# Optimization experiments

Hardware: AMD Instinct MI355X
Metric: run time of the kernel (lower is better)

The kernel has to match this reference:

```python
import jax
import jax.numpy as jnp
from jax import lax
import numpy as np

D_MODEL = 1024
BATCH = 4
SEQ = 8192
DEPTH = 2

CTX_LEN = 256
GRID_W = 64
MIX_WIDTH = D_MODEL
ATTN_HEAD_DIM = 64
ATTN_HEADS = MIX_WIDTH // (2 * ATTN_HEAD_DIM)
ATTN_KV_HEADS = ATTN_HEADS // 4
ATTN_GROUP = ATTN_HEADS // ATTN_KV_HEADS
ATTN_WIDTH = ATTN_HEADS * ATTN_HEAD_DIM
KV_WIDTH = ATTN_KV_HEADS * ATTN_HEAD_DIM
WINDOW = 128
BLOCK = 128
ROPE_BASE = 10000.0
RET_HEADS = 4
RET_WIDTH = MIX_WIDTH - ATTN_WIDTH
RET_V_DIM = RET_WIDTH // RET_HEADS
RET_QK_DIM = RET_V_DIM // 2
RET_QK_WIDTH = RET_HEADS * RET_QK_DIM
CHUNK = 128
IN_WIDTH = ATTN_WIDTH + 2 * KV_WIDTH + 2 * RET_QK_WIDTH + 2 * RET_WIDTH
D_FF = 256 * ((8 * D_MODEL // 3 + 255) // 256)
FFN_RESIDUAL = 0.5
N_MOD = 9
RMS_EPS = 1e-6
GN_EPS = 1e-5
NEG_INF = -1e30


def rmsnorm(x, g):
    xf = x.astype(jnp.float32)
    y = xf * lax.rsqrt(jnp.mean(xf * xf, axis=-1, keepdims=True) + RMS_EPS)
    return (y * g.astype(jnp.float32)).astype(x.dtype)


def rotate(x, ang):
    f = ang.shape[-1]
    cs = jnp.cos(ang)[:, None, :].astype(x.dtype)
    sn = jnp.sin(ang)[:, None, :].astype(x.dtype)
    x1, x2 = x[..., :f], x[..., f:]
    return jnp.concatenate([x1 * cs - x2 * sn, x2 * cs + x1 * sn], axis=-1)


def axial_rope_angles(n_tokens):
    rows = n_tokens // GRID_W
    row = jnp.repeat(jnp.arange(rows, dtype=jnp.float32), GRID_W)
    col = jnp.tile(jnp.arange(GRID_W, dtype=jnp.float32), rows)
    nf = ATTN_HEAD_DIM // 4
    inv = ROPE_BASE ** (-jnp.arange(nf, dtype=jnp.float32) / nf)
    return row[:, None] * inv, col[:, None] * inv


def apply_axial(x, ang_row, ang_col):
    half = ATTN_HEAD_DIM // 2
    return jnp.concatenate([rotate(x[..., :half], ang_row), rotate(x[..., half:], ang_col)], axis=-1)


def retention_angles(n_tokens):
    t = jnp.arange(n_tokens, dtype=jnp.float32)
    inv = ROPE_BASE ** (-jnp.linspace(0.0, 1.0, RET_QK_DIM // 2, dtype=jnp.float32))
    return t[:, None] * inv


def swiglu_sublayer(h, shift, scale, gate, g_pre, g_post, wi, wo):
    u = rmsnorm(h, g_pre) * (1 + scale) + shift
    a, b = jnp.split(u @ wi, 2, axis=-1)
    y = (jax.nn.silu(a) * b) @ wo
    return h + FFN_RESIDUAL * gate * rmsnorm(y, g_post)


def project(u, w):
    b, t = u.shape[:2]
    sizes = [ATTN_WIDTH, KV_WIDTH, KV_WIDTH, RET_QK_WIDTH, RET_QK_WIDTH, RET_WIDTH, RET_WIDTH]
    qa, ka, va, qr, kr, vr, gr = jnp.split(u @ w, [int(o) for o in np.cumsum(sizes)[:-1]], axis=-1)
    qa = qa.reshape(b, t, ATTN_HEADS, ATTN_HEAD_DIM)
    ka = ka.reshape(b, t, ATTN_KV_HEADS, ATTN_HEAD_DIM)
    va = va.reshape(b, t, ATTN_KV_HEADS, ATTN_HEAD_DIM)
    qr = qr.reshape(b, t, RET_HEADS, RET_QK_DIM)
    kr = kr.reshape(b, t, RET_HEADS, RET_QK_DIM) * (RET_QK_DIM ** -0.5)
    vr = vr.reshape(b, t, RET_HEADS, RET_V_DIM)
    return qa, ka, va, qr, kr, vr, gr


def window_attention(q, k, v, k_ctx, v_ctx, sink):
    b, s = q.shape[:2]
    nb = s // BLOCK
    qb = q.reshape(b, nb, BLOCK, ATTN_KV_HEADS, ATTN_GROUP, ATTN_HEAD_DIM)

    def band(t):
        tp = jnp.pad(t, ((0, 0), (BLOCK, BLOCK), (0, 0), (0, 0)))
        tp = tp.reshape(b, nb + 2, BLOCK, ATTN_KV_HEADS, ATTN_HEAD_DIM)
        return jnp.concatenate([tp[:, :-2], tp[:, 1:-1], tp[:, 2:]], axis=2)

    kb, vb = band(k), band(v)
    qpos = jnp.arange(nb)[:, None] * BLOCK + jnp.arange(BLOCK)[None, :]
    kpos = (jnp.arange(nb)[:, None] - 1) * BLOCK + jnp.arange(3 * BLOCK)[None, :]
    rel = kpos[:, None, :] - qpos[:, :, None]
    valid = (jnp.abs(rel) <= WINDOW) & (kpos[:, None, :] >= 0) & (kpos[:, None, :] < s)
    scale = ATTN_HEAD_DIM ** -0.5
    s_loc = jnp.einsum('bnqkgd,bnskd->bnkgqs', qb, kb).astype(jnp.float32) * scale
    s_loc = jnp.where(valid[None, :, None, None], s_loc, NEG_INF)
    s_ctx = jnp.einsum('bnqkgd,blkd->bnkgql', qb, k_ctx).astype(jnp.float32) * scale
    sk = sink.astype(jnp.float32).reshape(ATTN_KV_HEADS, ATTN_GROUP)[None, None, :, :, None, None]
    m = jnp.maximum(jnp.maximum(s_loc.max(-1, keepdims=True), s_ctx.max(-1, keepdims=True)), sk)
    e_loc = jnp.exp(s_loc - m)
    e_ctx = jnp.exp(s_ctx - m)
    denom = e_loc.sum(-1, keepdims=True) + e_ctx.sum(-1, keepdims=True) + jnp.exp(sk - m)
    out = (jnp.einsum('bnkgqs,bnskd->bnqkgd', (e_loc / denom).astype(v.dtype), vb)
           + jnp.einsum('bnkgql,blkd->bnqkgd', (e_ctx / denom).astype(v.dtype), v_ctx))
    return out.reshape(b, s, ATTN_WIDTH)


def context_attention(q, k, v, sink):
    b, l = q.shape[:2]
    qg = q.reshape(b, l, ATTN_KV_HEADS, ATTN_GROUP, ATTN_HEAD_DIM)
    sc = jnp.einsum('blkgd,bmkd->bkglm', qg, k).astype(jnp.float32) * (ATTN_HEAD_DIM ** -0.5)
    sk = sink.astype(jnp.float32).reshape(ATTN_KV_HEADS, ATTN_GROUP)[None, :, :, None, None]
    m = jnp.maximum(sc.max(-1, keepdims=True), sk)
    e = jnp.exp(sc - m)
    p = e / (e.sum(-1, keepdims=True) + jnp.exp(sk - m))
    out = jnp.einsum('bkglm,bmkd->blkgd', p.astype(v.dtype), v)
    return out.reshape(b, l, ATTN_WIDTH)


def decay_tables(log_g, strict):
    idx = jnp.arange(CHUNK, dtype=jnp.float32)
    diff = idx[:, None] - idx[None, :]
    mask = diff > 0 if strict else diff >= 0
    intra = jnp.where(mask[None], jnp.exp(jnp.maximum(diff, 0.0)[None] * log_g[:, None, None]), 0.0)
    xi = jnp.exp((idx + 1.0)[None, :] * log_g[:, None])
    zeta = jnp.exp((CHUNK - 1.0 - idx)[None, :] * log_g[:, None])
    return intra, xi, zeta, jnp.exp(CHUNK * log_g)


def retention_dir(q, k, v, log_g, s0, strict):
    b, t = q.shape[:2]
    n = t // CHUNK
    qc = q.reshape(b, n, CHUNK, RET_HEADS, RET_QK_DIM)
    kc = k.reshape(b, n, CHUNK, RET_HEADS, RET_QK_DIM)
    vc = v.reshape(b, n, CHUNK, RET_HEADS, RET_V_DIM)
    intra, xi, zeta, chunk_decay = decay_tables(log_g, strict)
    scores = jnp.einsum('bnqhd,bnshd->bnhqs', qc, kc) * intra
    out_inner = jnp.einsum('bnhqs,bnshe->bnqhe', scores, vc)
    kv = jnp.einsum('bnshd,hs,bnshe->nbhde', kc, zeta, vc)

    def step(state, kv_i):
        return chunk_decay[None, :, None, None] * state + kv_i, state

    _, s_prev = lax.scan(step, s0, kv)
    out_cross = jnp.einsum('bnqhd,hq,nbhde->bnqhe', qc, xi, s_prev)
    return (out_inner + out_cross).reshape(b, t, RET_HEADS, RET_V_DIM)


def bidirectional_retention(q, k, v, log_f, log_b, s_f, s_b):
    flip = lambda a: a[:, ::-1]
    out_f = retention_dir(q, k, v, log_f, s_f, False)
    out_b = flip(retention_dir(flip(q), flip(k), flip(v), log_b, s_b, True))
    return out_f + out_b


def context_state(k, v, log_g, reverse):
    l = k.shape[1]
    idx = jnp.arange(l, dtype=jnp.float32)
    w = jnp.exp((idx if reverse else (l - 1.0 - idx))[None, :] * log_g[:, None])
    return jnp.einsum('blhd,hl,blhe->bhde', k, w, v)


def retention_output(y, g, gn_gain):
    b, t = y.shape[:2]
    yf = y.astype(jnp.float32)
    mu = yf.mean(-1, keepdims=True)
    var = ((yf - mu) ** 2).mean(-1, keepdims=True)
    yn = (yf - mu) * lax.rsqrt(var + GN_EPS) * gn_gain.astype(jnp.float32).reshape(RET_HEADS, RET_V_DIM)
    return (jax.nn.silu(g.astype(jnp.float32)) * yn.reshape(b, t, RET_WIDTH)).astype(g.dtype)


def setup_inputs(seed: int = 0) -> dict:
    key = jax.random.key(seed)
    ks = jax.random.split(key, 18)
    nrm = jax.random.normal
    f32 = jnp.float32
    base_logit = jnp.log(2.0 ** (5.0 + jnp.arange(RET_HEADS, dtype=f32)) - 1.0)
    return {
        'x': nrm(ks[0], (BATCH, SEQ, D_MODEL), f32),
        'c': nrm(ks[1], (BATCH, D_MODEL), f32),
        'ctx': nrm(ks[2], (BATCH, CTX_LEN, D_MODEL), f32),
        'c_ctx': nrm(ks[3], (D_MODEL,), f32),
        'ada_w': nrm(ks[4], (DEPTH, D_MODEL, N_MOD * D_MODEL), f32) * (0.5 * D_MODEL ** -0.5),
        'ada_b': nrm(ks[5], (DEPTH, N_MOD * D_MODEL), f32) * 0.01,
        'norm_pre': 1.0 + 0.05 * nrm(ks[6], (DEPTH, 3, D_MODEL), f32),
        'norm_post': 1.0 + 0.05 * nrm(ks[7], (DEPTH, 3, D_MODEL), f32),
        'ffn1_wi': nrm(ks[8], (DEPTH, D_MODEL, 2 * D_FF), f32) * D_MODEL ** -0.5,
        'ffn1_wo': nrm(ks[9], (DEPTH, D_FF, D_MODEL), f32) * D_FF ** -0.5,
        'ffn2_wi': nrm(ks[10], (DEPTH, D_MODEL, 2 * D_FF), f32) * D_MODEL ** -0.5,
        'ffn2_wo': nrm(ks[11], (DEPTH, D_FF, D_MODEL), f32) * D_FF ** -0.5,
        'w_in': nrm(ks[12], (DEPTH, D_MODEL, IN_WIDTH), f32) * D_MODEL ** -0.5,
        'w_out': nrm(ks[13], (DEPTH, MIX_WIDTH, D_MODEL), f32) * MIX_WIDTH ** -0.5,
        'attn_sink': 0.5 * nrm(ks[14], (DEPTH, ATTN_HEADS), f32),
        'ret_decay_fwd': base_logit + 0.05 * nrm(ks[15], (DEPTH, RET_HEADS), f32),
        'ret_decay_bwd': base_logit + 0.05 * nrm(ks[16], (DEPTH, RET_HEADS), f32),
        'ret_gn': 1.0 + 0.05 * nrm(ks[17], (DEPTH, RET_WIDTH), f32),
    }


def reference(x, c, ctx, c_ctx, ada_w, ada_b, norm_pre, norm_post, ffn1_wi, ffn1_wo, ffn2_wi, ffn2_wo,
              w_in, w_out, attn_sink, ret_decay_fwd, ret_decay_bwd, ret_gn):
    b, s = x.shape[:2]
    ang_row, ang_col = axial_rope_angles(s)
    ang_ret = retention_angles(s)
    h, hc = x, ctx
    for l in range(DEPTH):
        last = l == DEPTH - 1
        mod = (jax.nn.silu(c) @ ada_w[l] + ada_b[l]).reshape(b, N_MOD, 1, D_MODEL)
        mod_c = (jax.nn.silu(c_ctx) @ ada_w[l] + ada_b[l]).reshape(N_MOD, 1, D_MODEL)

        h = swiglu_sublayer(h, mod[:, 0], mod[:, 1], mod[:, 2], norm_pre[l, 0], norm_post[l, 0], ffn1_wi[l], ffn1_wo[l])
        hc = swiglu_sublayer(hc, mod_c[0], mod_c[1], mod_c[2], norm_pre[l, 0], norm_post[l, 0], ffn1_wi[l], ffn1_wo[l])

        u = rmsnorm(h, norm_pre[l, 1]) * (1 + mod[:, 4]) + mod[:, 3]
        uc = rmsnorm(hc, norm_pre[l, 1]) * (1 + mod_c[4]) + mod_c[3]
        qa, ka, va, qr, kr, vr, gr = project(u, w_in[l])
        qac, kac, vac, qrc, krc, vrc, grc = project(uc, w_in[l])
        log_f = jax.nn.log_sigmoid(ret_decay_fwd[l].astype(jnp.float32))
        log_b = jax.nn.log_sigmoid(ret_decay_bwd[l].astype(jnp.float32))
        s_f = context_state(krc, vrc, log_f, reverse=False)
        s_b = context_state(krc, vrc, log_b, reverse=True)

        attn = window_attention(apply_axial(qa, ang_row, ang_col), apply_axial(ka, ang_row, ang_col), va,
                                kac, vac, attn_sink[l])
        ret = retention_output(bidirectional_retention(rotate(qr, ang_ret), rotate(kr, ang_ret), vr,
                                                       log_f, log_b, s_f, s_b), gr, ret_gn[l])
# ... rest of the reference not shown
```

## Files before the change

### kernel.hip

```cpp
#include <hip/hip_runtime.h>
#include <hip/hip_cooperative_groups.h>
#include <cstdio>
#include <cstdint>
namespace cg = cooperative_groups;
namespace pg8 {
#define PG8_LAS __attribute__((address_space(3)))
typedef unsigned short bf16_t;
typedef short bf16x8 __attribute__((ext_vector_type(8)));
typedef float f32x4 __attribute__((ext_vector_type(4)));
typedef unsigned u32x4 __attribute__((ext_vector_type(4)));
constexpr int BM = 256, BK = 64, HALF = 128, HTB = HALF * BK * 2  , STAGE_BYTES = 8 * HTB, NXCD = 8, WGM = 8;

__host__ __device__ __forceinline__ int lds_byte(int r, int c) { const int st = (r >> 4) * 2 + (c >> 5), rr = r & 15, cc = c & 31, ob = rr * 64 + cc * 2; return st * 1024 + (ob ^ (((ob >> 9) & 1) << 5)); }
__host__ __device__ __forceinline__ void stage_rc(int b, int& R, int& C) { const int st = b / 1024, sb = b % 1024, swz = sb ^ (((sb >> 9) & 1) << 5); R = (st >> 1) * 16 + swz / 64; C = (st & 1) * 32 + (swz % 64) / 2; }
__host__ __device__ __forceinline__ int perm32(int rho) { const int n = rho >> 4, i = rho & 15; return 8 * (i >> 2) + 4 * n + (i & 3); }

struct Unit { int pm, pn, ks; };
struct Gemm { const bf16_t* A; const bf16_t* Bt; int M, N, K, ld, ksplit; };

struct StaticOrder {
    int nM, nN, nwg, G, c;
    __host__ __device__ void init(int M, int N, int G_, int c_) { nM = M / BM; nN = N / BM; nwg = nM * nN; G = G_; c = c_; }
    __host__ __device__ bool next(int i, Unit& u) const {
        const long L = (long)i * G + c; if (L >= nwg) return false;
// ... 390 lines not shown
                        const f32x4 o = (hv[q][j] * r) * pa[j] + pb[j];
                        u32x2 w; w.x = pk2(o.x, o.y); w.y = pk2(o.z, o.w); *(u32x2*)(u + (size_t)row * DM + col) = w; }
                }
            }
        }
    }
}

__device__ __forceinline__ void norm_phase8(int nrows, const bf16_t* __restrict__ y, const bf16_t* __restrict__ ypart, int nsplit, const float* __restrict__ hs_lat, const float* __restrict__ hs_ctx, bf16_t* hb, float* __restrict__ out_f32,
                                           float rs, const float* __restrict__ mod_g, int gate_idx, const float* __restrict__ gpost,
                                           bool do_u, const float* __restrict__ mod_u, int shift_idx, int scale_idx, const float* __restrict__ gpre, bf16_t* __restrict__ u, int lane, int wave) {
    const int gw = blockIdx.x * 8 + wave, NGW = gridDim.x * 8, nlatch = NLAT >> 4, nitems = nlatch + (nrows - NLAT);
    for (int ch = gw; ch < nitems; ch += NGW) {
        const bool single = ch >= nlatch;
        const int row0 = single ? NLAT + (ch - nlatch) : ch * 16, set = row0 < NLAT ? row0 / SEQ : 4;
        f32x4 gg[4], pa[4], pb[4];
#pragma unroll
        for (int j = 0; j < 4; ++j) { const int col = 4 * lane + 256 * j;
            if (y) gg[j] = *(const f32x4*)(mod_g + (size_t)set * NMODC + gate_idx * DM + col) * *(const f32x4*)(gpost + col) * rs;
            if (do_u) { pa[j] = *(const f32x4*)(gpre + col) * (*(const f32x4*)(mod_u + (size_t)set * NMODC + scale_idx * DM + col) + 1.f); pb[j] = *(const f32x4*)(mod_u + (size_t)set * NMODC + shift_idx * DM + col); } }
#pragma unroll 1
        for (int g = 0; g < (single ? 6 : 16); g += 6) {
            u32x2 hw[6][4]; u32x2 yw[6][4];
#pragma unroll
            for (int q = 0; q < 6; ++q) { if ((single && q > 0) || g + q >= 16) continue;
                const int row = single ? row0 : row0 + g + q;
#pragma unroll
                for (int j = 0; j < 4; ++j) hw[q][j] = *(const u32x2*)(hb + (size_t)row * DM + 4 * lane + 256 * j);
                if (y && !(single && ypart)) {
#pragma unroll
                    for (int j = 0; j < 4; ++j) yw[q][j] = *(const u32x2*)(y + (size_t)row * DM + 4 * lane + 256 * j);
                } }
#pragma unroll
            for (int q = 0; q < 6; ++q) { if ((single && q > 0) || g + q >= 16) continue;
                const int row = single ? row0 : row0 + g + q;
                f32x4 hv[4];
#pragma unroll
                for (int j = 0; j < 4; ++j) { const u32x2 w = hw[q][j]; hv[j] = (f32x4){bflo(w.x), bfhi(w.x), bflo(w.y), bfhi(w.y)}; }
                if (y) {
                    f32x4 yv[4]; float ss = 0.f;
                    if (single && ypart) {
#pragma unroll
                        for (int j = 0; j < 4; ++j) yv[j] = (f32x4){0.f, 0.f, 0.f, 0.f};
#pragma unroll 1
                        for (int sp0 = 0; sp0 < nsplit; sp0 += 6) {
                            u32x2 t[6][4];
#pragma unroll
                            for (int s4 = 0; s4 < 6; ++s4) { const int sp_ = (sp0 + s4 < nsplit) ? sp0 + s4 : sp0;
#pragma unroll
                                for (int j = 0; j < 4; ++j) t[s4][j] = *(const u32x2*)(ypart + ((size_t)sp_ * NCTX + (row - NLAT)) * DM + 4 * lane + 256 * j); }
#pragma unroll
                            for (int s4 = 0; s4 < 6; ++s4) { if (sp0 + s4 < nsplit) {
#pragma unroll
                                for (int j = 0; j < 4; ++j) yv[j] = yv[j] + (f32x4){bflo(t[s4][j].x), bfhi(t[s4][j].x), bflo(t[s4][j].y), bfhi(t[s4][j].y)}; } }
                        }
                    }
#pragma unroll
                    for (int j = 0; j < 4; ++j) { const u32x2 w = yw[q][j];
                        if (!(single && ypart)) yv[j] = (f32x4){bflo(w.x), bfhi(w.x), bflo(w.y), bfhi(w.y)};
                        ss += (yv[j].x * yv[j].x + yv[j].y * yv[j].y) + (yv[j].z * yv[j].z + yv[j].w * yv[j].w); }
                    const float r = __builtin_amdgcn_rsqf(wave_sum(ss) * (1.f / DM) + RMS_EPS);
#pragma unroll
                    for (int j = 0; j < 4; ++j) { const int col = 4 * lane + 256 * j;
                        hv[j] = hv[j] + (yv[j] * r) * gg[j];
                        if (out_f32) *(f32x4*)(out_f32 + (size_t)row * DM + col) = hv[j];
                        else { u32x2 w; w.x = pk2(hv[j].x, hv[j].y); w.y = pk2(hv[j].z, hv[j].w); *(u32x2*)(hb + (size_t)row * DM + col) = w;
                               hv[j] = (f32x4){bflo(w.x), bfhi(w.x), bflo(w.y), bfhi(w.y)}; } }
                }
                if (do_u) {
                    float ss = 0.f;
#pragma unroll
                    for (int j = 0; j < 4; ++j) ss += (hv[j].x * hv[j].x + hv[j].y * hv[j].y) + (hv[j].z * hv[j].z + hv[j].w * hv[j].w);
                    const float r = __builtin_amdgcn_rsqf(wave_sum(ss) * (1.f / DM) + RMS_EPS);
#pragma unroll
                    for (int j = 0; j < 4; ++j) { const int col = 4 * lane + 256 * j;
                        const f32x4 o = (hv[j] * r) * pa[j] + pb[j];
                        u32x2 w; w.x = pk2(o.x, o.y); w.y = pk2(o.z, o.w); *(u32x2*)(u + (size_t)row * DM + col) = w; }
                }
            }
        }
    }
}

typedef unsigned long long u64_t;
__device__ __forceinline__ bf16x8 gld16(const bf16_t* p) { return *(const bf16x8*)p; }
__device__ __forceinline__ bf16x8 gld8x2(const bf16_t* p0, const bf16_t* p1) { const u32x2 a = *(const u32x2*)p0, b = *(const u32x2*)p1; u32x4 w; w.x = a.x; w.y = a.y; w.z = b.x; w.w = b.y; return __builtin_bit_cast(bf16x8, w); }
__device__ __forceinline__ float max4q(float v) { v = fmaxf(v, __shfl_xor(v, 16)); v = fmaxf(v, __shfl_xor(v, 32)); return v; }
__device__ __forceinline__ float sum4q(float v) { v += __shfl_xor(v, 16); v += __shfl_xor(v, 32); return v; }
constexpr int AT_STAGE = 16384;
__device__ __forceinline__ void attn_unit(LAS unsigned char* lds, int uid, const bf16_t* __restrict__ proj, const bf16_t* __restrict__ vt, bf16_t* __restrict__ mix, const float* sinkp, int tid, int lane, int wave) {
    constexpr float L2E = 1.4426950408889634f;
    const bool isctx = uid >= 1024;
    int b, kvh, nb, hp;
    if (!isctx) { hp = (uid >> 3) & 1; const int r_ = ((uid >> 4) << 3) | (uid & 7); kvh = r_ & 1; nb = (r_ >> 1) & 63; b = r_ >> 7; }
    else { const int c = uid - 1024; hp = c & 1; kvh = (c >> 1) & 1; nb = (c >> 2) & 1; b = c >> 3; }
    const int qrow0 = isctx ? NLAT + b * CTXL + nb * 128 : b * SEQ + nb * 128;
    const int qpos0 = nb * 128;
    const int fr = lane & 15, fq = lane >> 4;
    const int h = kvh * 4 + hp * 2 + (wave >> 2);
    const int qi0 = (wave & 3) * 32;
    const float sink2 = sinkp[h] * L2E;
    bf16x8 qf[2][2];
#pragma unroll
    for (int rt = 0; rt < 2; ++rt)
#pragma unroll
        for (int kc = 0; kc < 2; ++kc) qf[rt][kc] = gld16(proj + (size_t)(qrow0 + qi0 + rt * 16 + fr) * INW + C_QA + h * 64 + kc * 32 + fq * 8);
    float m2[2], lsum[2]; f32x4 O[2][4];
#pragma unroll
    for (int rt = 0; rt < 2; ++rt) { m2[rt] = sink2; lsum[rt] = (fq == 0) ? 1.f : 0.f;
#pragma unroll
        for (int dt = 0; dt < 4; ++dt) O[rt][dt] = (f32x4){0.f, 0.f, 0.f, 0.f}; }
    const int tb0 = isctx ? 0 : (nb == 0 ? 2 : 0), tb1 = isctx ? 0 : (nb == 63 ? 4 : 6), nband = tb1 - tb0, ntile = nband + 4;
    const int srow = tid >> 3, sch = tid & 7;
    const bf16_t* kg = proj + C_KA + kvh * 64 + sch * 8 + (size_t)srow * INW;
    const bf16_t* vg = vt + (size_t)(kvh * 64 + srow) * TROWS + sch * 8;
    const int sto = srow * 128 + ((sch ^ (srow & 7)) << 4);
    const int kr0 = (fr >> 2) * 8 + (fr & 3);
    const int ko00 = kr0 * 128 + (((fq) ^ (kr0 & 7)) << 4), ko01 = kr0 * 128 + (((4 + fq) ^ (kr0 & 7)) << 4);
    const int ko10 = (kr0 + 4) * 128 + (((fq) ^ ((kr0 + 4) & 7)) << 4), ko11 = (kr0 + 4) * 128 + (((4 + fq) ^ ((kr0 + 4) & 7)) << 4);
    const int vo0 = 8192 + fr * 128 + (((fq) ^ (fr & 7)) << 4), vo1 = 8192 + fr * 128 + (((4 + fq) ^ (fr & 7)) << 4);
#define AT_KROW(jj) (((jj) < nband) ? b * SEQ + (nb - 1) * 128 + (tb0 + (jj)) * 64 : NLAT + b * CTXL + ((jj) - nband) * 64)
    __syncthreads();
    u32x4 kreg, vreg;
    { const int kr = AT_KROW(0); kreg = *(const u32x4*)(kg + (size_t)kr * INW); vreg = *(const u32x4*)(vg + kr); }
    lds_st16(lds, sto, kreg); lds_st16(lds, 8192 + sto, vreg);
    if (ntile > 1) { const int kr = AT_KROW(1); kreg = *(const u32x4*)(kg + (size_t)kr * INW); vreg = *(const u32x4*)(vg + kr); }
    __syncthreads();
#pragma unroll 1
    for (int j = 0; j < ntile; ++j) {
        const bool band = j < nband;
        const int kp0 = (nb - 1) * 128 + (tb0 + j) * 64;
        LAS unsigned char* st = lds + (j & 1) * AT_STAGE;
        if (j + 1 < ntile) { LAS unsigned char* sn = lds + ((j + 1) & 1) * AT_STAGE; lds_st16(sn, sto, kreg); lds_st16(sn, 8192 + sto, vreg); }
        if (j + 2 < ntile) { const int kr = AT_KROW(j + 2); kreg = *(const u32x4*)(kg + (size_t)kr * INW); vreg = *(const u32x4*)(vg + kr); }
        f32x4 s[2][4];
#pragma unroll
        for (int pi = 0; pi < 2; ++pi) {
            const bf16x8 k00 = lds_ld16(st, pi * 4096 + ko00), k01 = lds_ld16(st, pi * 4096 + ko01), k10 = lds_ld16(st, pi * 4096 + ko10), k11 = lds_ld16(st, pi * 4096 + ko11);
#pragma unroll
            for (int rt = 0; rt < 2; ++rt) {
                s[rt][2 * pi] = mfma16(k00, qf[rt][0], (f32x4){0.f, 0.f, 0.f, 0.f}); s[rt][2 * pi] = mfma16(k01, qf[rt][1], s[rt][2 * pi]);
                s[rt][2 * pi + 1] = mfma16(k10, qf[rt][0], (f32x4){0.f, 0.f, 0.f, 0.f}); s[rt][2 * pi + 1] = mfma16(k11, qf[rt][1], s[rt][2 * pi + 1]); }
        }
        bf16x8 vf[4][2];
#pragma unroll
        for (int dt = 0; dt < 4; ++dt) { vf[dt][0] = lds_ld16(st, dt * 2048 + vo0); vf[dt][1] = lds_ld16(st, dt * 2048 + vo1); }
#pragma unroll
        for (int rt = 0; rt < 2; ++rt) {
            const int qlo = qpos0 + qi0 + rt * 16;
            if (band && (kp0 + 63 - qlo > 128 || qlo + 15 - kp0 > 128)) {
                const int dbase = (kp0 + fq * 8) - (qlo + fr);
#pragma unroll
                for (int n = 0; n < 4; ++n)
#pragma unroll
                    for (int r = 0; r < 4; ++r) { const int d = dbase + (n >> 1) * 32 + (n & 1) * 4 + r; if (d > 128 || d < -128) s[rt][n][r] = -1e30f; }
            }
            float mx = fmaxf(fmaxf(fmaxf(s[rt][0][0], s[rt][0][1]), fmaxf(s[rt][0][2], s[rt][0][3])), fmaxf(fmaxf(s[rt][1][0], s[rt][1][1]), fmaxf(s[rt][1][2], s[rt][1][3])));
            mx = fmaxf(mx, fmaxf(fmaxf(fmaxf(s[rt][2][0], s[rt][2][1]), fmaxf(s[rt][2][2], s[rt][2][3])), fmaxf(fmaxf(s[rt][3][0], s[rt][3][1]), fmaxf(s[rt][3][2], s[rt][3][3]))));
            mx = max4q(mx);
            const float mn = fmaxf(m2[rt], mx * L2E), alpha = __builtin_amdgcn_exp2f(m2[rt] - mn); m2[rt] = mn;
            float ps = 0.f;
#pragma unroll
            for (int n = 0; n < 4; ++n)
#pragma unroll
                for (int r = 0; r < 4; ++r) { const float pv = __builtin_amdgcn_exp2f(__builtin_fmaf(s[rt][n][r], L2E, -mn)); s[rt][n][r] = pv; ps += pv; }
            lsum[rt] = lsum[rt] * alpha + ps;
// ... 230 lines not shown
    unsigned sum, cnt, mine, sp = 0u;
    for (;;) {
        sum = 0u; cnt = 0u; mine = 0u;
#pragma unroll
        for (unsigned j = 0; j < 16; ++j) { const unsigned c = xb_ld(&bar[XB_XCNT(j)]); sum += c; cnt += (c > 0u) ? 1u : 0u; mine = (j == x) ? c : mine; }
        if (sum == G) break;
        __builtin_amdgcn_s_sleep(1);
        if ((++sp & 255u) == 0u) { if (xb_ld(&bar[XB_TMO])) break; if (sp > XB_SPIN_CAP) { atomicAdd(&bar[XB_TMO], 1u); break; } }
    }
    nloc = mine > 0u ? mine : 1u; nx = cnt > 0u ? cnt : 1u;
}
__device__ __forceinline__ void xcd_barrier(const XcdBarrier& b) {
    asm volatile("s_waitcnt vmcnt(0)" ::: "memory");
    __syncthreads();
    if (threadIdx.x == 0) {
        unsigned* bar = b.bar;
        __builtin_amdgcn_s_waitcnt(0);
        unsigned nloc = b.st[0], nx = b.st[1];
        if (nloc == 0u) { xcd_barrier_complete(bar, b.x, nloc, nx); b.st[0] = nloc; b.st[1] = nx; }
        const unsigned old = xb_add(&bar[XB_XSUB(b.x)], 1u);
        const unsigned gen = old / nloc;
        if (old + 1u == (gen + 1u) * nloc) {
            __builtin_amdgcn_fence(__ATOMIC_RELEASE, "agent");
            asm volatile("s_waitcnt vmcnt(0)" ::: "memory");
            const unsigned og = xb_add(&bar[XB_TOP], 1u);
            const unsigned tg = og / nx;
            if (og + 1u == (tg + 1u) * nx) xb_add(&bar[XB_TOPGEN], 1u);
            else XB_SPIN(xb_ld(&bar[XB_TOPGEN]) == tg, bar);
            __builtin_amdgcn_fence(__ATOMIC_ACQUIRE, "agent");
            xb_add(&bar[XB_XGEN(b.x)], 1u);
            asm volatile("s_waitcnt vmcnt(0)" ::: "memory");
        } else {
            XB_SPIN(xb_ld(&bar[XB_XGEN(b.x)]) == gen, bar);
            __builtin_amdgcn_fence(__ATOMIC_ACQUIRE, "agent");
            asm volatile("s_waitcnt vmcnt(0)" ::: "memory");
        }
    }
    __syncthreads();
}


struct AnyOrder {
    pg8::StaticOrder so; int S, pm0, nN, nwg, G, c;
    __device__ __forceinline__ void init_static(int M, int N, int G_, int c_) { so.init(M, N, G_, c_); S = 1; pm0 = 0; nN = 0; nwg = 0; G = G_; c = c_; }
    __device__ __forceinline__ void init_split(int pm0_, int nMt, int nN_, int S_, int G_, int c_) { so.init(0, 0, G_, c_); S = S_; pm0 = pm0_; nN = nN_; nwg = nMt * nN_ * S_; G = G_; c = c_; }
    __device__ __forceinline__ bool next(int i, pg8::Unit& u) const {
        if (S == 1) return so.next(i, u);
        const int L = i * G + c; if (L >= nwg) return false;
        const int t = L / S; u.ks = L - t * S; u.pn = t % nN; u.pm = pm0 + t / nN; return true;
    }
    __device__ __forceinline__ void a_ready(const pg8::Unit&) const {}
    __device__ __forceinline__ void done(const pg8::Unit&) const {}
};
struct EpiAny {
    static constexpr bool PERM = true, AFTER_DRAIN = false;
    bf16_t* O; int ldc; int mode; unsigned char* ws;
    __device__ __forceinline__ void operator()(const f32x4 (&acc)[2][2][4][2], const pg8::Unit& u, int wr, int wc, int fr, int fq) const {
        const int row0 = u.pm * 256 + wr * 64 + fr;
        if (mode == 2) {
            const int col0 = u.pn * 256 + wc * 32 + 8 * fq;
            const bool lat = u.pm < NLAT / 256;
#pragma unroll
            for (int ai = 0; ai < 2; ++ai)
#pragma unroll
                for (int m = 0; m < 4; ++m) { const int row = row0 + ai * 128 + m * 16, pos = row & (SEQ - 1);
                    bf16_t* rowp = O + (size_t)row * INW + col0;
#pragma unroll
                    for (int bj = 0; bj < 2; ++bj) { f32x4 v0 = acc[ai][bj][m][0], v1 = acc[ai][bj][m][1];
                        const int cb = u.pn * 256 + bj * 128 + wc * 32;
                        if (lat && (cb < C_VA || (cb >= C_QR && cb < C_VR))) {
                            const f32x2* cs = (cb < C_VA) ? (const f32x2*)(ws + WS_AX) + (((wc & 1) ? 128 + (pos & 63) : (pos >> 6)) * 16 + 4 * fq) : (const f32x2*)(ws + WS_RET) + ((size_t)pos * 32 + 16 * (wc & 1) + 4 * fq);
                            const f32x4 t01 = *(const f32x4*)cs, t23 = *(const f32x4*)(cs + 2);
                            const float c0 = t01.x, s0 = t01.y, c1 = t01.z, s1 = t01.w, c2 = t23.x, s2 = t23.y, c3 = t23.z, s3 = t23.w;
                            const f32x4 x1 = v0, x2 = v1;
                            v0[0] = x1[0] * c0 - x2[0] * s0; v1[0] = x2[0] * c0 + x1[0] * s0;
                            v0[1] = x1[1] * c1 - x2[1] * s1; v1[1] = x2[1] * c1 + x1[1] * s1;
                            v0[2] = x1[2] * c2 - x2[2] * s2; v1[2] = x2[2] * c2 + x1[2] * s2;
                            v0[3] = x1[3] * c3 - x2[3] * s3; v1[3] = x2[3] * c3 + x1[3] * s3;
                        }
                        const bool isV = (cb >= C_VA && cb < C_QR) || (cb >= C_VR && cb < C_GR), isKr = (cb >= C_KR && cb < C_VR);
                        if (!isV) { u32x4 w; w.x = pk2(v0[0], v0[1]); w.y = pk2(v0[2], v0[3]); w.z = pk2(v1[0], v1[1]); w.w = pk2(v1[2], v1[3]);
                            *(u32x4*)(rowp + bj * 128) = w; }
                        if (isV || isKr) {
                            const unsigned w0 = pk2(v0[0], v0[1]), w1 = pk2(v0[2], v0[3]), w2 = pk2(v1[0], v1[1]), w3 = pk2(v1[2], v1[3]);
                            const bool odd = fr & 1;
                            const unsigned sx = odd ? w0 : w2, sy = odd ? w1 : w3;
                            const unsigned nx = (unsigned)__builtin_amdgcn_update_dpp(0, (int)sx, 0xB1, 0xF, 0xF, true), ny = (unsigned)__builtin_amdgcn_update_dpp(0, (int)sy, 0xB1, 0xF, 0xF, true);
                            const unsigned mx = odd ? w2 : w0, my = odd ? w3 : w1;
                            const unsigned lo_a = odd ? nx : mx, hi_a = odd ? mx : nx, lo_b = odd ? ny : my, hi_b = odd ? my : ny;
                            const unsigned c0 = (lo_a & 0xffffu) | (hi_a << 16), c1 = (lo_a >> 16) | (hi_a & 0xffff0000u), c2 = (lo_b & 0xffffu) | (hi_b << 16), c3 = (lo_b >> 16) | (hi_b & 0xffff0000u);
                            const int f0 = (isV ? (cb >= C_VR ? cb - C_VR + 128 : cb - C_VA) : cb - C_KR) + 8 * fq + (odd ? 4 : 0);
                            bf16_t* tp = (bf16_t*)(ws + (isV ? WS_VT : WS_KT)) + (size_t)f0 * TROWS + (row & ~1);
                            *(unsigned*)tp = c0; *(unsigned*)(tp + TROWS) = c1; *(unsigned*)(tp + 2 * (size_t)TROWS) = c2; *(unsigned*)(tp + 3 * (size_t)TROWS) = c3; }
                    } }
        } else if (mode == 3) {
            const int col0 = u.pn * 256 + wc * 32 + 8 * fq;
            bf16_t* P = (bf16_t*)(ws + WS_PART) + (size_t)u.ks * NCTX * DM;
#pragma unroll
            for (int ai = 0; ai < 2; ++ai)
#pragma unroll
                for (int m = 0; m < 4; ++m) { bf16_t* rowp = P + (size_t)(row0 + ai * 128 + m * 16 - NLAT) * DM + col0;
#pragma unroll
                    for (int bj = 0; bj < 2; ++bj) { const f32x4 v0 = acc[ai][bj][m][0], v1 = acc[ai][bj][m][1];
                        u32x4 w; w.x = pk2(v0[0], v0[1]); w.y = pk2(v0[2], v0[3]); w.z = pk2(v1[0], v1[1]); w.w = pk2(v1[2], v1[3]);
                        *(u32x4*)(rowp + bj * 128) = w; } }
        } else if (mode == 0) {
            const int col0 = u.pn * 256 + wc * 32 + 8 * fq;
#pragma unroll
            for (int ai = 0; ai < 2; ++ai)
#pragma unroll
                for (int m = 0; m < 4; ++m) { bf16_t* rowp = O + (size_t)(row0 + ai * 128 + m * 16) * ldc + col0;
#pragma unroll
                    for (int bj = 0; bj < 2; ++bj) { const f32x4 v0 = acc[ai][bj][m][0], v1 = acc[ai][bj][m][1];
                        u32x4 w; w.x = pk2(v0[0], v0[1]); w.y = pk2(v0[2], v0[3]); w.z = pk2(v1[0], v1[1]); w.w = pk2(v1[2], v1[3]);
                        *(u32x4*)(rowp + bj * 128) = w; } }
        } else {
            const int col0 = u.pn * 128 + wc * 32 + 8 * fq;
#pragma unroll
            for (int ai = 0; ai < 2; ++ai)
#pragma unroll
                for (int m = 0; m < 4; ++m) { bf16_t* rowp = O + (size_t)(row0 + ai * 128 + m * 16) * DFF + col0;
                    const f32x4 a0 = acc[ai][0][m][0], a1 = acc[ai][0][m][1], b0 = acc[ai][1][m][0], b1 = acc[ai][1][m][1];
                    u32x4 w; w.x = pk2(silu_f(a0[0]) * b0[0], silu_f(a0[1]) * b0[1]); w.y = pk2(silu_f(a0[2]) * b0[2], silu_f(a0[3]) * b0[3]);
                    w.z = pk2(silu_f(a1[0]) * b1[0], silu_f(a1[1]) * b1[1]); w.w = pk2(silu_f(a1[2]) * b1[2], silu_f(a1[3]) * b1[3]);
                    *(u32x4*)rowp = w; }
        }
    }
};

__global__ void __launch_bounds__(NTHREADS) fwd_megakernel(Params p) {
    extern __shared__ __attribute__((aligned(16))) unsigned char smem[];
    LAS unsigned char* lds = (LAS unsigned char*)smem;
    cg::grid_group grid = cg::this_grid();
    constexpr int NSTEPS = 2 + 2 * 12;
    {
        int tid0 = threadIdx.x; asm volatile("" : "+v"(tid0));
        if (tid0 == 0) { ((volatile LAS unsigned*)(lds + LDS_BYTES - 64))[0] = 0u; ((volatile LAS unsigned*)(lds + LDS_BYTES - 64))[1] = 0u; }
    }
    const XcdBarrier xbar = xcd_barrier_post((unsigned*)(p.ws + WS_BAR), (volatile LAS unsigned*)(lds + LDS_BYTES - 64));
    {
        int tid0 = threadIdx.x; asm volatile("" : "+v"(tid0));
        p0_phase(p, lds, tid0, tid0 & 63, __builtin_amdgcn_readfirstlane(tid0 >> 6));
        if (p.ws == nullptr) grid.sync();
        xcd_barrier(xbar);
    }
#pragma unroll 1
    for (int st = 1; st < NSTEPS; ++st) {
        int tid = threadIdx.x; asm volatile("" : "+v"(tid));
        const int lane = tid & 63, wave = __builtin_amdgcn_readfirstlane(tid >> 6);
        unsigned char* ws = p.ws;
        const float* mod = (const float*)(ws + WS_MOD);
        const f32x2* rettab = (const f32x2*)(ws + WS_RET);
        const f32x2* axtab = (const f32x2*)(ws + WS_AX);
        bf16_t* hb = (bf16_t*)(ws + WS_H);
        bf16_t* ub = (bf16_t*)(ws + WS_U);
        bf16_t* yb = (bf16_t*)(ws + WS_Y);
        bf16_t* mixb = (bf16_t*)(ws + WS_U);
        bf16_t* actb = (bf16_t*)(ws + WS_ACT);
        bf16_t* projb = actb;
        bf16_t* kvb = (bf16_t*)(ws + WS_KV);
        bf16_t* spb = (bf16_t*)(ws + WS_SP);
        const bf16_t* vtb = (const bf16_t*)(ws + WS_VT); const bf16_t* ktb = (const bf16_t*)(ws + WS_KT);
        const float* npre = p.in[6]; const float* npost = p.in[7];
        {
            const int l = st < 2 ? 0 : (st - 2) / 12, k = st < 2 ? -1 : (st - 2) % 12;
            const bool last = (l == 1);
            const bf16_t* wl = (const bf16_t*)(ws + WS_W + (size_t)l * SZ_WL);
            const float* modl = mod + (size_t)l * 5 * NMODC;
            const int MR = last ? NLAT : TROWS;
            if (k == 0 || k == 1 || k == 3 || k == 7 || k == 9 || k == 10) {
                const bf16_t* A; const bf16_t* B; bf16_t* O; int M, N, K, ldc, mode;
                if (k == 0)      { A = ub;   B = wl + OW_WI1 / 2;  O = actb;  M = TROWS; N = NWI; K = DM;  ldc = DFF; mode = 1; }
                else if (k == 1) { A = actb; B = wl + OW_WO1 / 2;  O = yb;    M = NLAT;  N = DM;  K = DFF; ldc = DM;  mode = 0; }
                else if (k == 3) { A = ub;   B = wl + OW_WIN / 2;  O = projb; M = TROWS; N = INW; K = DM;  ldc = INW; mode = 2; }
                else if (k == 7) { A = mixb; B = wl + OW_WOUT / 2; O = yb;    M = NLAT;  N = DM;  K = DM;  ldc = DM;  mode = 0; }
                else if (k == 9) { A = ub;   B = wl + OW_WI2 / 2;  O = actb;  M = MR;    N = NWI; K = DM;  ldc = DFF; mode = 1; }
                else             { A = actb; B = wl + OW_WO2 / 2;  O = yb;    M = NLAT;  N = DM;  K = DFF; ldc = DM;  mode = 0; }
                {
                    pg8::Gemm g{A, B, M, N, K, K, 0}; AnyOrder S; S.init_static(M, N, (int)gridDim.x, (int)blockIdx.x);
                    EpiAny E{O, ldc, mode, ws};
                    pg8::gemm_phase<EpiAny, AnyOrder, true, true>(lds, g, S, E);
                }
                if ((k == 1 || k == 7 || k == 10) && (k == 1 || !last)) {
                    pg8::Gemm g{A, B, TROWS, N, 256, K, 256}; AnyOrder S; S.init_split(NLAT / 256, NCTX / 256, N / 256, K / 256, (int)gridDim.x, (int)blockIdx.x);
                    EpiAny E{O, ldc, 3, ws};
                    pg8::gemm_phase<EpiAny, AnyOrder, true, true>(lds, g, S, E);
                }
            } else if (k == -1 || k == 2 || k == 8 || k == 11) {
                const bf16_t* y = (k == -1) ? nullptr : yb;
                const bool first = (l == 0 && k <= 2);
                const float* hs_lat = first ? p.in[0] : nullptr; const float* hs_ctx = first ? p.in[2] : nullptr;
                int nrows, gate_idx, post_i, shift_idx, scale_idx, pre_i; float rs; bool do_u = true; const float* mod_u = modl;
                if (k == -1)     { nrows = TROWS; gate_idx = 0; post_i = 0;         rs = 0.f;  shift_idx = 0; scale_idx = 1; pre_i = 0; }
                else if (k == 2) { nrows = TROWS; gate_idx = 2; post_i = l * 3 + 0; rs = 0.5f; shift_idx = 3; scale_idx = 4; pre_i = l * 3 + 1; }
                else if (k == 8) { nrows = MR;    gate_idx = 5; post_i = l * 3 + 1; rs = 1.0f; shift_idx = 6; scale_idx = 7; pre_i = l * 3 + 2; }
                else             { nrows = MR;    gate_idx = 8; post_i = l * 3 + 2; rs = 0.5f; shift_idx = 0; scale_idx = 1; pre_i = last ? 0 : (l + 1) * 3; do_u = !last; mod_u = last ? modl : modl + 5 * NMODC; }
                if (first) norm_phase(nrows, y, (const bf16_t*)(ws + WS_PART), (k == 8) ? 4 : 11, hs_lat, hs_ctx, hb, (last && k == 11) ? p.out : nullptr, rs, modl, gate_idx, npost + post_i * DM, do_u, mod_u, shift_idx, scale_idx, npre + pre_i * DM, ub, lane, wave);
                else norm_phase8(nrows, y, (const bf16_t*)(ws + WS_PART), (k == 8) ? 4 : 11, hs_lat, hs_ctx, hb, (last && k == 11) ? p.out : nullptr, rs, modl, gate_idx, npost + post_i * DM, do_u, mod_u, shift_idx, scale_idx, npre + pre_i * DM, ub, lane, wave);
            } else if (k == 4) {
                const int NA = last ? 1024 : 1056;
                for (int u = blockIdx.x; u < NA; u += gridDim.x) attn_unit(lds, u, projb, vtb, mixb, p.in[14] + l * 8, tid, lane, wave);
                kv_phase(lds, (int)((blockIdx.x + gridDim.x / 2) % gridDim.x), NCH * 4, vtb, ktb, kvb, p.in[15] + l * 4, p.in[16] + l * 4, tid, lane, wave);
            } else if (k == 5) {
                scan_phase(kvb, spb, p.in[15] + l * 4, p.in[16] + l * 4, !last, tid);
            } else {
                const int NR = last ? 1024 : NCH * 4;
                retout_phase(lds, NR, projb, vtb, mixb, spb, p.in[15] + l * 4, p.in[16] + l * 4, p.in[17] + l * 512, tid, lane, wave);
            }
        }
        if (st + 1 < NSTEPS) xcd_barrier(xbar);
    }
}

extern "C" void kernel_launch(void* const* d_in, const int* in_sizes, int n_in, void* d_out, int out_size, void* d_ws, size_t ws_size, hipStream_t stream) {
    static int grid_blocks = 0;
    if (grid_blocks == 0) {
        if (n_in != 18 || ws_size < WS_END) { fprintf(stderr, "kernel_launch: unexpected n_in %d or workspace %zu < %zu\n", n_in, ws_size, (size_t)WS_END); grid_blocks = -1; return; }
        int dev = 0, cus = 0, per_cu = 0;
        hipGetDevice(&dev);
        hipDeviceGetAttribute(&cus, hipDeviceAttributeMultiprocessorCount, dev);
        if (hipFuncSetAttribute((const void*)fwd_megakernel, hipFuncAttributeMaxDynamicSharedMemorySize, LDS_BYTES) != hipSuccess) fprintf(stderr, "kernel_launch: hipFuncSetAttribute failed\n");
        if (hipOccupancyMaxActiveBlocksPerMultiprocessor(&per_cu, (const void*)fwd_megakernel, NTHREADS, LDS_BYTES) != hipSuccess || per_cu < 1) { fprintf(stderr, "kernel_launch: occupancy query gave %d\n", per_cu); per_cu = 1; }
        (void)hipGetLastError();
        grid_blocks = cus * 1;
        if (grid_blocks % 8) grid_blocks -= grid_blocks % 8;
    }
    if (grid_blocks < 0) return;
    if (hipMemsetAsync((char*)d_ws + WS_BAR, 0, XCD_BAR_WORDS * 4, stream) != hipSuccess) { fprintf(stderr, "kernel_launch: hipMemsetAsync of the barrier words failed\n"); return; }
    Params p{};
    for (int i = 0; i < 18; ++i) p.in[i] = (const float*)d_in[i];
    p.out = (float*)d_out; p.ws = (unsigned char*)d_ws;
    void* args[] = {&p};
    hipError_t e = hipLaunchCooperativeKernel((const void*)fwd_megakernel, dim3(grid_blocks), dim3(NTHREADS), args, LDS_BYTES, stream);
    if (e != hipSuccess) fprintf(stderr, "cooperative launch failed: %s (grid %d)\n", hipGetErrorString(e), grid_blocks);
}
```

Before: 3.337 ms.

## Add dedicated batched pre-norm phase and simplify transposed K/V epilogue stores

Adds a specialised prenorm_phase for the first norm step that only normalises the fp32 input hidden states. It loads eight rows at a time to raise memory-level parallelism and skips the general norm_phase residual and gate path. Separately, the GEMM epilogue that writes transposed V and K-retention tiles drops the DPP lane-pair shuffle that built packed 32-bit writes and instead issues eight scalar 16-bit stores per lane. The second change removes shuffle work but produces narrower, less coalesced global writes.

```diff
diff --git a/kernel.hip b/kernel.hip
--- a/kernel.hip
+++ b/kernel.hip
@@ -496,6 +496,41 @@
     }
 }
 
+__device__ __forceinline__ void prenorm_phase(int nrows, const float* __restrict__ hs_lat, const float* __restrict__ hs_ctx, const float* __restrict__ mod_u, int shift_idx, int scale_idx,
+                                              const float* __restrict__ gpre, bf16_t* __restrict__ u, int lane, int wave) {
+    const int gw = blockIdx.x * 8 + wave, NGW = gridDim.x * 8, nlatch = NLAT >> 4, nitems = nlatch + (nrows - NLAT);
+    for (int ch = gw; ch < nitems; ch += NGW) {
+        const bool single = ch >= nlatch;
+        const int row0 = single ? NLAT + (ch - nlatch) : ch * 16, set = row0 < NLAT ? row0 / SEQ : 4;
+        f32x4 pa[4], pb[4];
+#pragma unroll
+        for (int j = 0; j < 4; ++j) { const int col = 4 * lane + 256 * j;
+            pa[j] = *(const f32x4*)(gpre + col) * (*(const f32x4*)(mod_u + (size_t)set * NMODC + scale_idx * DM + col) + 1.f); pb[j] = *(const f32x4*)(mod_u + (size_t)set * NMODC + shift_idx * DM + col); }
+#pragma unroll 1
+        for (int g = 0; g < (single ? 8 : 16); g += 8) {
+            f32x4 hv[8][4];
+#pragma unroll
+            for (int q = 0; q < 8; ++q) { if (single && q > 0) continue;
+                const int row = single ? row0 : row0 + g + q;
+                const float* hs = row < NLAT ? hs_lat + (size_t)row * DM : hs_ctx + (size_t)(row - NLAT) * DM;
+#pragma unroll
+                for (int j = 0; j < 4; ++j) hv[q][j] = *(const f32x4*)(hs + 4 * lane + 256 * j); }
+#pragma unroll
+            for (int q = 0; q < 8; ++q) { if (single && q > 0) continue;
+                const int row = single ? row0 : row0 + g + q;
+                float ss = 0.f;
+#pragma unroll
+                for (int j = 0; j < 4; ++j) ss += (hv[q][j].x * hv[q][j].x + hv[q][j].y * hv[q][j].y) + (hv[q][j].z * hv[q][j].z + hv[q][j].w * hv[q][j].w);
+                const float r = __builtin_amdgcn_rsqf(wave_sum(ss) * (1.f / DM) + RMS_EPS);
+#pragma unroll
+                for (int j = 0; j < 4; ++j) { const int col = 4 * lane + 256 * j;
+                    const f32x4 o = (hv[q][j] * r) * pa[j] + pb[j];
+                    u32x2 w; w.x = pk2(o.x, o.y); w.y = pk2(o.z, o.w); *(u32x2*)(u + (size_t)row * DM + col) = w; }
+            }
+        }
+    }
+}
+
 typedef unsigned long long u64_t;
 __device__ __forceinline__ bf16x8 gld16(const bf16_t* p) { return *(const bf16x8*)p; }
 __device__ __forceinline__ bf16x8 gld8x2(const bf16_t* p0, const bf16_t* p1) { const u32x2 a = *(const u32x2*)p0, b = *(const u32x2*)p1; u32x4 w; w.x = a.x; w.y = a.y; w.z = b.x; w.w = b.y; return __builtin_bit_cast(bf16x8, w); }
@@ -892,16 +927,10 @@
                         if (!isV) { u32x4 w; w.x = pk2(v0[0], v0[1]); w.y = pk2(v0[2], v0[3]); w.z = pk2(v1[0], v1[1]); w.w = pk2(v1[2], v1[3]);
                             *(u32x4*)(rowp + bj * 128) = w; }
                         if (isV || isKr) {
-                            const unsigned w0 = pk2(v0[0], v0[1]), w1 = pk2(v0[2], v0[3]), w2 = pk2(v1[0], v1[1]), w3 = pk2(v1[2], v1[3]);
-                            const bool odd = fr & 1;
-                            const unsigned sx = odd ? w0 : w2, sy = odd ? w1 : w3;
-                            const unsigned nx = (unsigned)__builtin_amdgcn_update_dpp(0, (int)sx, 0xB1, 0xF, 0xF, true), ny = (unsigned)__builtin_amdgcn_update_dpp(0, (int)sy, 0xB1, 0xF, 0xF, true);
-                            const unsigned mx = odd ? w2 : w0, my = odd ? w3 : w1;
-                            const unsigned lo_a = odd ? nx : mx, hi_a = odd ? mx : nx, lo_b = odd ? ny : my, hi_b = odd ? my : ny;
-                            const unsigned c0 = (lo_a & 0xffffu) | (hi_a << 16), c1 = (lo_a >> 16) | (hi_a & 0xffff0000u), c2 = (lo_b & 0xffffu) | (hi_b << 16), c3 = (lo_b >> 16) | (hi_b & 0xffff0000u);
-                            const int f0 = (isV ? (cb >= C_VR ? cb - C_VR + 128 : cb - C_VA) : cb - C_KR) + 8 * fq + (odd ? 4 : 0);
-                            bf16_t* tp = (bf16_t*)(ws + (isV ? WS_VT : WS_KT)) + (size_t)f0 * TROWS + (row & ~1);
-                            *(unsigned*)tp = c0; *(unsigned*)(tp + TROWS) = c1; *(unsigned*)(tp + 2 * (size_t)TROWS) = c2; *(unsigned*)(tp + 3 * (size_t)TROWS) = c3; }
+                            bf16_t* tp = isV ? (bf16_t*)(ws + WS_VT) + (size_t)((cb >= C_VR ? cb - C_VR + 128 : cb - C_VA) + 8 * fq) * TROWS + row
+                                             : (bf16_t*)(ws + WS_KT) + (size_t)(cb - C_KR + 8 * fq) * TROWS + row;
+                            tp[0] = (bf16_t)f2bf(v0[0]); tp[TROWS] = (bf16_t)f2bf(v0[1]); tp[2 * TROWS] = (bf16_t)f2bf(v0[2]); tp[3 * TROWS] = (bf16_t)f2bf(v0[3]);
+                            tp[4 * (size_t)TROWS] = (bf16_t)f2bf(v1[0]); tp[5 * (size_t)TROWS] = (bf16_t)f2bf(v1[1]); tp[6 * (size_t)TROWS] = (bf16_t)f2bf(v1[2]); tp[7 * (size_t)TROWS] = (bf16_t)f2bf(v1[3]); }
                     } }
         } else if (mode == 3) {
             const int col0 = u.pn * 256 + wc * 32 + 8 * fq;
@@ -1005,7 +1034,8 @@
                 else if (k == 2) { nrows = TROWS; gate_idx = 2; post_i = l * 3 + 0; rs = 0.5f; shift_idx = 3; scale_idx = 4; pre_i = l * 3 + 1; }
                 else if (k == 8) { nrows = MR;    gate_idx = 5; post_i = l * 3 + 1; rs = 1.0f; shift_idx = 6; scale_idx = 7; pre_i = l * 3 + 2; }
                 else             { nrows = MR;    gate_idx = 8; post_i = l * 3 + 2; rs = 0.5f; shift_idx = 0; scale_idx = 1; pre_i = last ? 0 : (l + 1) * 3; do_u = !last; mod_u = last ? modl : modl + 5 * NMODC; }
-                if (first) norm_phase(nrows, y, (const bf16_t*)(ws + WS_PART), (k == 8) ? 4 : 11, hs_lat, hs_ctx, hb, (last && k == 11) ? p.out : nullptr, rs, modl, gate_idx, npost + post_i * DM, do_u, mod_u, shift_idx, scale_idx, npre + pre_i * DM, ub, lane, wave);
+                if (k == -1) prenorm_phase(nrows, p.in[0], p.in[2], mod_u, shift_idx, scale_idx, npre + pre_i * DM, ub, lane, wave);
+                else if (first) norm_phase(nrows, y, (const bf16_t*)(ws + WS_PART), (k == 8) ? 4 : 11, hs_lat, hs_ctx, hb, (last && k == 11) ? p.out : nullptr, rs, modl, gate_idx, npost + post_i * DM, do_u, mod_u, shift_idx, scale_idx, npre + pre_i * DM, ub, lane, wave);
                 else norm_phase8(nrows, y, (const bf16_t*)(ws + WS_PART), (k == 8) ? 4 : 11, hs_lat, hs_ctx, hb, (last && k == 11) ? p.out : nullptr, rs, modl, gate_idx, npost + post_i * DM, do_u, mod_u, shift_idx, scale_idx, npre + pre_i * DM, ub, lane, wave);
             } else if (k == 4) {
                 const int NA = last ? 1024 : 1056;
```

Result: no change. 3.278 ms (-1.7%).
